# Performance work log

Measured on AMD Instinct MI355X. Metric: run time of the kernel, lower is better.

## Reference

```python
import jax
import jax.numpy as jnp
from jax import lax

D_MODEL = 1024
BATCH = 2
SEQ = 8192
DEPTH = 2

GRID_W = 64
CTX_LEN = 256
EPS = 1e-6

LSTM_HEADS = 4
LSTM_DIM = 128
LSTM_WIDTH = LSTM_HEADS * LSTM_DIM
LSTM_CONV = 5
LSTM_CHUNK = 128

ATTN_HEADS = 8
ATTN_KV_HEADS = 2
ATTN_GROUP = ATTN_HEADS // ATTN_KV_HEADS
ATTN_DIM = 64
ATTN_WINDOW = 128
ATTN_BLOCK = 128
ROPE_BASE = 10000.0

AB_SPLITS = (LSTM_WIDTH, LSTM_WIDTH, LSTM_WIDTH, LSTM_WIDTH, 4 * LSTM_HEADS,
             ATTN_HEADS * ATTN_DIM, ATTN_KV_HEADS * ATTN_DIM, ATTN_KV_HEADS * ATTN_DIM)
AB_IN = sum(AB_SPLITS)
AB_OFFSETS = tuple(sum(AB_SPLITS[:i + 1]) for i in range(len(AB_SPLITS) - 1))
AB_MIX = LSTM_WIDTH + ATTN_HEADS * ATTN_DIM

GM_CHUNK = 128
GM_GROUPS = 8
GM_HALF = 2 * D_MODEL

N_EXPERTS = 16
EC_FACTOR = 2
D_EXPERT = D_MODEL


def rmsnorm(x, g):
    xf = x.astype(jnp.float32)
    y = xf * lax.rsqrt(jnp.mean(xf * xf, axis=-1, keepdims=True) + EPS)
    return (y * g.astype(jnp.float32)).astype(x.dtype)


def layernorm(x, g, b):
    xf = x.astype(jnp.float32)
    mu = jnp.mean(xf, axis=-1, keepdims=True)
    var = jnp.mean(jnp.square(xf - mu), axis=-1, keepdims=True)
    return ((xf - mu) * lax.rsqrt(var + EPS) * g.astype(jnp.float32) + b.astype(jnp.float32)).astype(x.dtype)


def adaln(cond, w, b):
    m = jax.nn.silu(cond) @ w + b
    return jnp.split(m[..., None, :], 6, axis=-1)


def modulate(x, g, shift, scale):
    return rmsnorm(x, g) * (1 + scale) + shift


def axial_rope(n, dim):
    rows = n // GRID_W
    row = jnp.repeat(jnp.arange(rows), GRID_W).astype(jnp.float32)
    col = jnp.tile(jnp.arange(GRID_W), rows).astype(jnp.float32)
    nf = dim // 4
    inv = ROPE_BASE ** (-jnp.arange(nf, dtype=jnp.float32) / nf)
    ang = jnp.concatenate([row[:, None] * inv, col[:, None] * inv], axis=-1)
    return jnp.cos(ang), jnp.sin(ang)


def apply_rope(x, cos, sin):
    x1, x2 = jnp.split(x.astype(jnp.float32), 2, axis=-1)
    c = cos[None, :, None, :]
    s = sin[None, :, None, :]
    return jnp.concatenate([x1 * c - x2 * s, x2 * c + x1 * s], axis=-1).astype(x.dtype)


def centred_depthwise_conv(x, w):
    return lax.conv_general_dilated(
        x, w[:, None, :].astype(x.dtype), window_strides=(1,),
        padding=[(LSTM_CONV // 2, LSTM_CONV // 2)],
        dimension_numbers=('NWC', 'WIO', 'NWC'), feature_group_count=x.shape[-1])


def zero_state(batch):
    return (jnp.zeros((batch, LSTM_HEADS, LSTM_DIM, LSTM_DIM), jnp.float32),
            jnp.zeros((batch, LSTM_HEADS, LSTM_DIM), jnp.float32),
            jnp.zeros((batch, LSTM_HEADS), jnp.float32))


def mlstm_state_update(state, k, v, logi, logf):
    cm, nv, m = state
    b = jnp.cumsum(logf, axis=-1)
    g = b[..., -1]
    w = g[..., None] - b + logi
    m_new = jnp.maximum(g + m, jnp.max(w, axis=-1))
    decay = jnp.exp(g + m - m_new)
    wt = jnp.exp(w - m_new[..., None])
    c_new = decay[..., None, None] * cm + jnp.einsum('bhl,bhlv,bhlk->bhvk', wt, v, k)
    n_new = decay[..., None] * nv + jnp.einsum('bhl,bhlk->bhk', wt, k)
    return (c_new, n_new, m_new)


def mlstm_chunk(state, q, k, v, logi, logf):
    cm, nv, m = state
    length = q.shape[-2]
    b = jnp.cumsum(logf, axis=-1)
    order = jnp.tril(jnp.ones((length, length), bool))
    log_d = jnp.where(order, b[..., :, None] - b[..., None, :] + logi[..., None, :], -jnp.inf)
    log_inter = b + m[..., None]
    m_row = jnp.maximum(log_inter, jnp.max(log_d, axis=-1))
    s = jnp.einsum('bhqd,bhkd->bhqk', q, k) * jnp.exp(log_d - m_row[..., None])
    a = jnp.exp(log_inter - m_row)
    num = jnp.einsum('bhqk,bhkv->bhqv', s, v) + a[..., None] * jnp.einsum('bhvk,bhqk->bhqv', cm, q)
    den = jnp.sum(s, axis=-1) + a * jnp.einsum('bhk,bhqk->bhq', nv, q)
    h = num / jnp.maximum(jnp.abs(den), jnp.exp(-m_row))[..., None]
    return mlstm_state_update(state, k, v, logi, logf), h


def mlstm_scan(q, k, v, logi, logf, state0):
    bsz, heads, n, d = q.shape
    nc = n // LSTM_CHUNK

    def to_chunks(t):
        t = t.reshape(t.shape[:2] + (nc, LSTM_CHUNK) + t.shape[3:])
        return jnp.moveaxis(t, 2, 0)

    state, h = lax.scan(lambda st, xs: mlstm_chunk(st, *xs), state0,
                        tuple(to_chunks(t) for t in (q, k, v, logi, logf)))
    return jnp.moveaxis(h, 0, 2).reshape(bsz, heads, n, d), state


def mlstm_inputs(aq, ak, av, ag, conv_w, gate_b):
    bsz, n, _ = aq.shape
    qk = jax.nn.silu(centred_depthwise_conv(jnp.concatenate([aq, ak], axis=-1), conv_w))
    q, k = jnp.split(qk, 2, axis=-1)
    heads = lambda t: t.reshape(bsz, n, LSTM_HEADS, LSTM_DIM).transpose(0, 2, 1, 3).astype(jnp.float32)
    gates = (ag + gate_b).astype(jnp.float32).reshape(bsz, n, 4, LSTM_HEADS).transpose(2, 0, 3, 1)
    fwd = (gates[0], jax.nn.log_sigmoid(gates[1]))
    bwd = (gates[2], jax.nn.log_sigmoid(gates[3]))
    return heads(q), heads(k) * LSTM_DIM ** -0.5, heads(av), fwd, bwd


def mlstm_output(h, o, g):
    bsz, heads, n, d = h.shape
    h = h.transpose(0, 2, 1, 3)
    h = h * lax.rsqrt(jnp.mean(h * h, axis=-1, keepdims=True) + EPS)
    h = h.reshape(bsz, n, heads * d) * g.astype(jnp.float32)
    return (h * jax.nn.sigmoid(o.astype(jnp.float32))).astype(o.dtype)


def window_attn(q, k, v, kc, vc, sink):
    bsz, n = q.shape[0], q.shape[1]
    nb = n // ATTN_BLOCK
    nctx = kc.shape[1]
    qb = q.reshape(bsz, nb, ATTN_BLOCK, ATTN_KV_HEADS, ATTN_GROUP, ATTN_DIM)

    def windows(t):
        tp = jnp.pad(t, ((0, 0), (ATTN_BLOCK, ATTN_BLOCK), (0, 0), (0, 0)))
        tp = tp.reshape(bsz, nb + 2, ATTN_BLOCK, ATTN_KV_HEADS, ATTN_DIM)
        return jnp.concatenate([tp[:, :-2], tp[:, 1:-1], tp[:, 2:]], axis=2)

    kw, vw = windows(k), windows(v)
    qpos = jnp.arange(nb)[:, None] * ATTN_BLOCK + jnp.arange(ATTN_BLOCK)[None]
    kpos = jnp.arange(nb)[:, None] * ATTN_BLOCK - ATTN_BLOCK + jnp.arange(3 * ATTN_BLOCK)[None]
    valid = ((jnp.abs(qpos[:, :, None] - kpos[:, None, :]) <= ATTN_WINDOW)
             & (kpos[:, None, :] >= 0) & (kpos[:, None, :] < n))
    scale = ATTN_DIM ** -0.5
    s_loc = jnp.einsum('bnqgrd,bnkgd->bngrqk', qb, kw).astype(jnp.float32) * scale
    s_loc = jnp.where(valid[None, :, None, None], s_loc, -jnp.inf)
    s_ctx = jnp.einsum('bnqgrd,bcgd->bngrqc', qb, kc).astype(jnp.float32) * scale
    s_sink = jnp.broadcast_to(sink.reshape(ATTN_KV_HEADS, ATTN_GROUP).astype(jnp.float32)[None, None, :, :, None, None],
                              s_loc.shape[:-1] + (1,))
    p = jax.nn.softmax(jnp.concatenate([s_loc, s_ctx, s_sink], axis=-1), axis=-1).astype(v.dtype)
    w3 = 3 * ATTN_BLOCK
    out = (jnp.einsum('bngrqk,bnkgd->bnqgrd', p[..., :w3], vw)
           + jnp.einsum('bngrqc,bcgd->bnqgrd', p[..., w3:w3 + nctx], vc))
    return out.reshape(bsz, n, ATTN_HEADS * ATTN_DIM)


def context_attn(q, k, v, sink):
    bsz, nctx = q.shape[0], q.shape[1]
    qg = q.reshape(bsz, nctx, ATTN_KV_HEADS, ATTN_GROUP, ATTN_DIM)
    s = jnp.einsum('bqgrd,bkgd->bgrqk', qg, k).astype(jnp.float32) * ATTN_DIM ** -0.5
    s_sink = jnp.broadcast_to(sink.reshape(ATTN_KV_HEADS, ATTN_GROUP).astype(jnp.float32)[None, :, :, None, None],
                              s.shape[:-1] + (1,))
    p = jax.nn.softmax(jnp.concatenate([s, s_sink], axis=-1), axis=-1).astype(v.dtype)
    out = jnp.einsum('bgrqk,bkgd->bqgrd', p[..., :nctx], v)
    return out.reshape(bsz, nctx, ATTN_HEADS * ATTN_DIM)


def mixer_ab(hx, hc, ctx_needed, w_in, conv_w, gate_b, head_g, sink, w_out, cos, sin):
    bsz, n, _ = hx.shape
    nctx = hc.shape[1]
    aqx, akx, avx, aox, agx, bqx, bkx, bvx = jnp.split(hx @ w_in, AB_OFFSETS, axis=-1)
    aqc, akc, avc, aoc, agc, bqc, bkc, bvc = jnp.split(hc @ w_in, AB_OFFSETS, axis=-1)
    rev = lambda t: jnp.flip(t, axis=2)

    qx, kx, vx, fx, bx = mlstm_inputs(aqx, akx, avx, agx, conv_w, gate_b)
    qc, kc, vc, fc, bc = mlstm_inputs(aqc, akc, avc, agc, conv_w, gate_b)
    zero = zero_state(bsz)
    if ctx_needed:
        hcf, st_f = mlstm_scan(qc, kc, vc, fc[0], fc[1], zero)
        hcb, st_b = mlstm_scan(rev(qc), rev(kc), rev(vc), rev(bc[0]), rev(bc[1]), zero)
    else:
        st_f = mlstm_state_update(zero, kc, vc, fc[0], fc[1])
        st_b = mlstm_state_update(zero, rev(kc), rev(vc), rev(bc[0]), rev(bc[1]))
    hxf, _ = mlstm_scan(qx, kx, vx, fx[0], fx[1], st_f)
    hxb, _ = mlstm_scan(rev(qx), rev(kx), rev(vx), rev(bx[0]), rev(bx[1]), st_b)
    a_x = mlstm_output(hxf + rev(hxb), aox, head_g)

    q_lat = apply_rope(bqx.reshape(bsz, n, ATTN_HEADS, ATTN_DIM), cos, sin)
    k_lat = apply_rope(bkx.reshape(bsz, n, ATTN_KV_HEADS, ATTN_DIM), cos, sin)
    v_lat = bvx.reshape(bsz, n, ATTN_KV_HEADS, ATTN_DIM)
    k_ctx = bkc.reshape(bsz, nctx, ATTN_KV_HEADS, ATTN_DIM)
    v_ctx = bvc.reshape(bsz, nctx, ATTN_KV_HEADS, ATTN_DIM)
    b_x = window_attn(q_lat, k_lat, v_lat, k_ctx, v_ctx, sink)

    y_x = jnp.concatenate([a_x, b_x], axis=-1) @ w_out
    y_c = None
    if ctx_needed:
        a_c = mlstm_output(hcf + rev(hcb), aoc, head_g)
        b_c = context_attn(bqc.reshape(bsz, nctx, ATTN_HEADS, ATTN_DIM), k_ctx, v_ctx, sink)
        y_c = jnp.concatenate([a_c, b_c], axis=-1) @ w_out
    return y_x, y_c


def mixer_chunk_gmlp(h, w_in, ln_g, ln_b, w_s, b_s, w_out):
    bsz, n, _ = h.shape
    u, v = jnp.split(jax.nn.gelu(h @ w_in), 2, axis=-1)
    v = layernorm(v, ln_g, ln_b).reshape(bsz, n // GM_CHUNK, GM_CHUNK, GM_GROUPS, GM_HALF // GM_GROUPS)
    v = jnp.einsum('gpq,bnqgc->bnpgc', w_s, v) + b_s.T[None, None, :, :, None]
    return (u * v.reshape(bsz, n, GM_HALF)) @ w_out


def ec_moe(h, w_router, w_gate, w_up, w_down):
    n, d = h.shape[1], h.shape[2]
    cap = max(1, EC_FACTOR * n // N_EXPERTS)
    aff = jax.nn.softmax((h @ w_router).astype(jnp.float32), axis=-1)
    gate, idx = lax.top_k(jnp.swapaxes(aff, 1, 2), cap)
    xe = jax.vmap(lambda hb, ib: hb[ib])(h, idx)
    hid = jax.nn.silu(jnp.einsum('becd,edf->becf', xe, w_gate)) * jnp.einsum('becd,edf->becf', xe, w_up)
# ... rest of the reference not shown
```

## Files before the change

kernel.hip:

```cpp
#include <hip/hip_runtime.h>
#include <hip/hip_cooperative_groups.h>
#include <cstdio>
namespace cg = cooperative_groups;

#define DI __device__ __forceinline__
typedef unsigned short bf16_t;
using bf16x8 = __attribute__((ext_vector_type(8))) short;
using s16x4 = __attribute__((ext_vector_type(4))) short;
using f32x16 = __attribute__((ext_vector_type(16))) float;
#define MFMA(a, b, c) __builtin_amdgcn_mfma_f32_32x32x16_bf16((a), (b), (c), 0, 0, 0)

#ifndef COOP
#define COOP 1
#endif

constexpr int DM = 1024, NBAT = 2, SEQ = 8192, NTOK = NBAT * SEQ, CTXL = 256, NROW = NTOK + NBAT * CTXL;
constexpr int PLD = 2816;
constexpr int NSTEP = 66;
constexpr float EPS = 1e-6f;

constexpr size_t al256(size_t x) { return (x + 255) & ~(size_t)255; }
constexpr size_t O_BAR = 0;
constexpr size_t O_WIN = 16384;
constexpr size_t O_WOUT = O_WIN + al256((size_t)PLD * 1024 * 2);
// ... 260 lines not shown
      y.y = xv[i].y * rstd * g4.y * (1.f + c4.y) + s4.y;
      y.z = xv[i].z * rstd * g4.z * (1.f + c4.z) + s4.z;
      y.w = xv[i].w * rstd * g4.w * (1.f + c4.w) + s4.w;
      yv[i] = y;
      uint2 o; o.x = pack2(y.x, y.y); o.y = pack2(y.z, y.w);
      *(uint2*)(HA + (size_t)row * 1024 + col) = o;
    }
    if (MODE != 0) {
      float mine = 0.f;
#pragma unroll 1
      for (int e4 = 0; e4 < 16; e4 += 4) {
        float pe0 = 0.f, pe1 = 0.f, pe2 = 0.f, pe3 = 0.f;
#pragma unroll
        for (int i = 0; i < 4; ++i) {
          const float* wp = wt + e4 * 1024 + (i * 64 + lane) * 4;
          const float4 wa = *(const float4*)(wp), wb = *(const float4*)(wp + 1024), wc = *(const float4*)(wp + 2048), wd = *(const float4*)(wp + 3072);
          pe0 += yv[i].x * wa.x + yv[i].y * wa.y + yv[i].z * wa.z + yv[i].w * wa.w;
          pe1 += yv[i].x * wb.x + yv[i].y * wb.y + yv[i].z * wb.z + yv[i].w * wb.w;
          pe2 += yv[i].x * wc.x + yv[i].y * wc.y + yv[i].z * wc.z + yv[i].w * wc.w;
          pe3 += yv[i].x * wd.x + yv[i].y * wd.y + yv[i].z * wd.z + yv[i].w * wd.w;
        }
#pragma unroll
        for (int o = 32; o > 0; o >>= 1) {
          const float q0 = __shfl_xor(pe0, o), q1 = __shfl_xor(pe1, o), q2 = __shfl_xor(pe2, o), q3 = __shfl_xor(pe3, o);
          pe0 += q0; pe1 += q1; pe2 += q2; pe3 += q3;
        }
        const int el = (lane & 15) - e4;
        mine = el == 0 ? pe0 : (el == 1 ? pe1 : (el == 2 ? pe2 : (el == 3 ? pe3 : mine)));
      }
      const int e = lane & 15;
      if (MODE == 1) {
        float val = mine + p.ab_gate_b[e];
        if (((e >> 2) & 1) == 1) val = logsigf(val);
        if (lane < 16) ((float*)(p.ws + O_GL))[(size_t)row * 16 + lane] = val;
      } else {
        float mx = mine;
#pragma unroll
        for (int o = 8; o > 0; o >>= 1) mx = fmaxf(mx, __shfl_xor(mx, o));
        const float ex = expf(mine - mx);
        float sum = ex;
#pragma unroll
        for (int o = 8; o > 0; o >>= 1) sum += __shfl_xor(sum, o);
        if (lane < 16) ((float*)(p.ws + O_AFF))[((size_t)(row >> 13) * 16 + lane) * 8192 + (row & 8191)] = ex / sum;
        if (lane < 16) ((int*)(p.ws + O_INV))[(size_t)row * 16 + lane] = 0;
      }
    }
  }
}

template <bool DENSEA, class Epi>
DI void gemm_tile(const bf16_t* Abase, const unsigned (&aoff)[8], const bf16_t* Bbase, unsigned boff, int K, char* smem, Epi&& epi) {
  bf16_t* sA = (bf16_t*)smem;
  bf16_t* sB = sA + 256 * 72;
  const int t = tid(), lane = t & 63, w = t >> 6, wm = w >> 1, wn = w & 1, r = lane & 31, hh = lane >> 5;
  const int lrow = t >> 3, lcol = (t & 7) * 8;
  const unsigned bst = 32u * (unsigned)K;
  f32x16 acc[4][2];
#pragma unroll
  for (int i = 0; i < 4; ++i) { acc[i][0] = fzero(); acc[i][1] = fzero(); }
  uint4 A0, A1, A2, A3, A4, A5, A6, A7, B0, B1, B2, B3;
#define GLOADT(kn_) { \
    const bf16_t* Ak_ = Abase + (kn_); const bf16_t* Bk_ = Bbase + (kn_);     \
    if (DENSEA) { \
      A0 = *(const uint4*)(Ak_ + aoff[0]); A1 = *(const uint4*)((Ak_ + bst) + aoff[0]); A2 = *(const uint4*)((Ak_ + 2 * bst) + aoff[0]); A3 = *(const uint4*)((Ak_ + 3 * bst) + aoff[0]); \
      A4 = *(const uint4*)((Ak_ + 4 * bst) + aoff[0]); A5 = *(const uint4*)((Ak_ + 5 * bst) + aoff[0]); A6 = *(const uint4*)((Ak_ + 6 * bst) + aoff[0]); A7 = *(const uint4*)((Ak_ + 7 * bst) + aoff[0]); \
    } else { \
      A0 = *(const uint4*)(Ak_ + aoff[0]); A1 = *(const uint4*)(Ak_ + aoff[1]); A2 = *(const uint4*)(Ak_ + aoff[2]); A3 = *(const uint4*)(Ak_ + aoff[3]); \
      A4 = *(const uint4*)(Ak_ + aoff[4]); A5 = *(const uint4*)(Ak_ + aoff[5]); A6 = *(const uint4*)(Ak_ + aoff[6]); A7 = *(const uint4*)(Ak_ + aoff[7]); \
    } \
    B0 = *(const uint4*)(Bk_ + boff); B1 = *(const uint4*)((Bk_ + bst) + boff); B2 = *(const uint4*)((Bk_ + 2 * bst) + boff); B3 = *(const uint4*)((Bk_ + 3 * bst) + boff); }
  GLOADT(0)
  const int so = lrow * 72 + lcol;
  const bf16_t* cA = sA + (wm * 128 + r) * 72 + hh * 8;
  const bf16_t* cB = sB + (wn * 64 + r) * 72 + hh * 8;
  const int KT = K >> 6;
  for (int kt = 0; kt < KT; ++kt) {
    __syncthreads();
    *(uint4*)(sA + so) = A0; *(uint4*)(sA + so + 32 * 72) = A1; *(uint4*)(sA + so + 64 * 72) = A2; *(uint4*)(sA + so + 96 * 72) = A3;
    *(uint4*)(sA + so + 128 * 72) = A4; *(uint4*)(sA + so + 160 * 72) = A5; *(uint4*)(sA + so + 192 * 72) = A6; *(uint4*)(sA + so + 224 * 72) = A7;
    *(uint4*)(sB + so) = B0; *(uint4*)(sB + so + 32 * 72) = B1; *(uint4*)(sB + so + 64 * 72) = B2; *(uint4*)(sB + so + 96 * 72) = B3;
    __syncthreads();
    { const int kn = (kt + 1 < KT ? kt + 1 : kt) * 64; GLOADT(kn) }
    __builtin_amdgcn_sched_barrier(0);
#pragma unroll
    for (int ks = 0; ks < 4; ++ks) {
      const bf16x8 b0 = *(const bf16x8*)(cB + ks * 16), b1 = *(const bf16x8*)(cB + 32 * 72 + ks * 16);
#pragma unroll
      for (int mi = 0; mi < 4; ++mi) {
        const bf16x8 a = *(const bf16x8*)(cA + mi * 32 * 72 + ks * 16);
        acc[mi][0] = MFMA(a, b0, acc[mi][0]);
        acc[mi][1] = MFMA(a, b1, acc[mi][1]);
      }
      if (ks == 1) __builtin_amdgcn_sched_barrier(0);
    }
    __builtin_amdgcn_sched_barrier(0);
  }
#undef GLOADT
  epi(acc, wm * 128, wn * 64, r, hh);
}

struct TileWalk {
  int L, Lend, nl;
  DI TileWalk(int T, const char* smem) {
    const volatile unsigned* xw = (const volatile unsigned*)(smem + 73728);
    const int nloc = (int)xw[0], sb = (int)xw[2], rk = (int)xw[3];
    int G = (int)gridDim.x;
    asm volatile("" : "+s"(G));
    nl = nloc;
    L = (T * sb) / G + rk; Lend = (T * (sb + nloc)) / G;
  }
  DI bool valid() const { return L < Lend; }
  DI void next() { L += nl; }
  DI void get(int SM, int SN, int nsn, int& mt, int& nt) const {
    const int s = L / (SM * SN), wi = L % (SM * SN);
    mt = (s / nsn) * SM + wi / SN; nt = (s % nsn) * SN + wi % SN;
  }
};

template <class MakeEpi>
DI void gemm_dense(const bf16_t* A, const bf16_t* Bt, int M, int N, int K, int SM, int SN, char* smem, MakeEpi&& mk) {
  const int t = tid(), lrow = t >> 3, lcol = (t & 7) * 8;
  const int ntn = N >> 7, ntm = M >> 8;
  for (TileWalk tw(ntn * ntm, smem); tw.valid(); tw.next()) {
    int mt, nt; tw.get(SM, SN, ntn / SN, mt, nt);
    unsigned aoff[8];
#pragma unroll
    for (int i = 0; i < 8; ++i) aoff[i] = (unsigned)(lrow + 32 * i) * (unsigned)K + (unsigned)lcol;
    gemm_tile<true>(A + (size_t)mt * 256 * K, aoff, Bt + (size_t)(nt * 128) * K, (unsigned)lrow * (unsigned)K + (unsigned)lcol, K, smem, mk(mt * 256, nt * 128));
  }
}

DI void phase_prep2(const Params& p, char* smem) {
  bf16_t* T = (bf16_t*)smem;
  const bf16_t* P = (const bf16_t*)(p.ws + O_P);
  bf16_t* Qc = (bf16_t*)(p.ws + O_QC); bf16_t* Kc = (bf16_t*)(p.ws + O_KC);
  bf16_t* KT = (bf16_t*)(p.ws + O_KT); bf16_t* VT = (bf16_t*)(p.ws + O_VT);
  bf16_t* RQ = (bf16_t*)(p.ws + O_RQ); bf16_t* RK = (bf16_t*)(p.ws + O_RK);
  bf16_t* AVTX = (bf16_t*)(p.ws + O_AVTX); bf16_t* AVTC = (bf16_t*)(p.ws + O_AVTC);
  const int t = tid();
  for (int item = blockIdx.x; item < 132 * 6; item += gridDim.x) {
    const int sc = item / 6, part = item % 6;
    const bool isx = sc < 128;
    const int row0 = sc * 128;
    const int seq_lo = isx ? (sc >> 6) * 8192 : NTOK + ((sc - 128) >> 1) * 256;
    const int seq_hi = seq_lo + (isx ? 8192 : 256);
    if (part < 4) {
      const int h = part;
      const int col8 = t & 15, rsub = t >> 4;
      for (int pass = 0; pass < 3; ++pass) {
        if (pass == 2 && !isx) break;
        const int pcol = (pass == 0 ? 512 : (pass == 1 ? 1024 : 0)) + h * 128 + col8 * 8;
        float cw[5][8];
        if (pass != 1) {
#pragma unroll
          for (int j = 0; j < 5; ++j)
#pragma unroll
            for (int e = 0; e < 8; ++e) cw[j][e] = p.ab_conv_w[j * 1024 + (pass == 0 ? 512 : 0) + h * 128 + col8 * 8 + e];
        }
        for (int i = 0; i < 8; ++i) {
          const int rl = rsub + 16 * i, row = row0 + rl;
          uint4 o;
          if (pass == 1) {
            o = *(const uint4*)(P + (size_t)row * PLD + pcol);
          } else {
            float a[8];
#pragma unroll
            for (int e = 0; e < 8; ++e) a[e] = 0.f;
#pragma unroll
            for (int j = 0; j < 5; ++j) {
              const int rr = row + j - 2;
              if (rr >= seq_lo && rr < seq_hi) {
                const bf16x8 v = *(const bf16x8*)(P + (size_t)rr * PLD + pcol);
#pragma unroll
                for (int e = 0; e < 8; ++e) a[e] += cw[j][e] * bf2f((bf16_t)v[e]);
              }
            }
            const float scl = pass == 0 ? 0.08838834764831845f : 1.f;
// ... 154 lines not shown
      tmax = fmaxf(tmax, s[i]);
    }
    tmax = fmaxf(tmax, __shfl_xor(tmax, 32));
    const float mn = fmaxf(m, tmax), corr = __expf(m - mn);
    m = mn; l *= corr;
#pragma unroll
    for (int i = 0; i < 16; ++i) { o0[i] *= corr; o1[i] *= corr; }
#pragma unroll
    for (int i = 0; i < 16; ++i) { s[i] = __expf(s[i] - mn); l += s[i]; }
    const bf16x8 pf0 = pack8(s[0], s[1], s[2], s[3], s[4], s[5], s[6], s[7]);
    const bf16x8 pf1 = pack8(s[8], s[9], s[10], s[11], s[12], s[13], s[14], s[15]);
    o0 = MFMA(ldfrag2(vt, vt + 8), pf0, o0);
    o1 = MFMA(ldfrag2(vt + 32 * 40, vt + 32 * 40 + 8), pf0, o1);
    o0 = MFMA(ldfrag2(vt + 16, vt + 24), pf1, o0);
    o1 = MFMA(ldfrag2(vt + 32 * 40 + 16, vt + 32 * 40 + 24), pf1, o1);
    if (tile + 1 < ntile) { *(uint4*)(sKt + (cur ^ 1) * 32 * 72 + skoff) = gk; *(uint4*)(sVt + (cur ^ 1) * 64 * 40 + svoff) = gv; }
    __syncthreads();
  }
#undef ATT_LOAD
  l += __shfl_xor(l, 32);
  const float inv = 1.f / l;
  bf16_t* dst = MIX + qrow * 1024 + 512 + hq * 64;
#pragma unroll
  for (int q4 = 0; q4 < 4; ++q4) {
    const int d = 8 * q4 + 4 * hh;
    uint2 u;
    u.x = pack2(o0[4 * q4] * inv, o0[4 * q4 + 1] * inv); u.y = pack2(o0[4 * q4 + 2] * inv, o0[4 * q4 + 3] * inv);
    *(uint2*)(dst + d) = u;
    u.x = pack2(o1[4 * q4] * inv, o1[4 * q4 + 1] * inv); u.y = pack2(o1[4 * q4 + 2] * inv, o1[4 * q4 + 3] * inv);
    *(uint2*)(dst + 32 + d) = u;
  }
}

DI void mlstm_local_item(const Params& p, int item, char* smem) {
  float* gs = (float*)smem;
  float* wv = gs + 512;
  float* msc = wv + 256;
  int t_ = tid();
  asm volatile("" : "+v"(t_));
  const int t = t_, lane = t & 63, w = t >> 6, wm = w >> 1, wn = w & 1, r = lane & 31, hh = lane >> 5;
  const int bh = item / NSTEP, nc = item % NSTEP, b = bh >> 2, h = bh & 3;
  const int sc = nc < 2 ? 128 + b * 2 + nc : b * 64 + (nc - 2);
  const int row0 = sc * 128;
  const float* GL = (const float*)(p.ws + O_GL);
  const bf16_t* KT = (const bf16_t*)(p.ws + O_KT) + (size_t)(sc * 4 + h) * 16384;
  const bf16_t* VT = (const bf16_t*)(p.ws + O_VT) + (size_t)(sc * 4 + h) * 16384;
  char* sK = smem + 8192;
  char* sV = sK + 32768;
#pragma unroll
  for (int i = 0; i < 8; ++i) {
    const int q = t + 256 * i, row = q >> 4, cc = q & 15;
    const int so = row * 256 + ((cc ^ (row & 15)) << 4);
    *(uint4*)(sK + so) = *(const uint4*)(KT + row * 128 + cc * 8);
    *(uint4*)(sV + so) = *(const uint4*)(VT + row * 128 + cc * 8);
  }
  for (int i = t; i < 512; i += 256) { const int ty = i >> 7, s = i & 127; gs[i] = GL[(size_t)(row0 + s) * 16 + ty * 4 + h]; }
  __syncthreads();
  {
    const int dir = t >> 7, s = t & 127;
    float wval, tot = 0.f;
    if (dir == 0) {
      float bsum = 0.f;
      for (int j = 0; j < 128; ++j) { const float f = gs[128 + j]; tot += f; if (j <= s) bsum += f; }
      wval = tot - bsum + gs[s];
    } else {
      float pre = 0.f;
      for (int j = 0; j < 128; ++j) { const float f = gs[384 + j]; tot += f; if (j < s) pre += f; }
      wval = pre + gs[256 + s];
    }
    wv[dir * 128 + s] = wval;
    if (s == 0) msc[dir] = tot;
  }
  __syncthreads();
  {
    const int dir = t >> 7, s = t & 127;
    float mx = -INFINITY;
    for (int j = 0; j < 128; ++j) mx = fmaxf(mx, wv[dir * 128 + j]);
    const float wval = wv[dir * 128 + s];
    __syncthreads();
    wv[dir * 128 + s] = expf(wval - mx);
    if (s == 0) msc[2 + dir] = mx;
  }
  __syncthreads();
  float* DC = (float*)(p.ws + O_DC);
#pragma unroll 1
  for (int d = 0; d < 2; ++d) {
    f32x16 acc[2][2];
#pragma unroll
    for (int i = 0; i < 2; ++i)
#pragma unroll
      for (int j = 0; j < 2; ++j) acc[i][j] = fzero();
#pragma unroll 2
    for (int ks = 0; ks < 8; ++ks) {
      const int xo = ((ks * 2 + hh) ^ (r & 15)) << 4;
      const bf16x8 ra0 = *(const bf16x8*)(sV + (wm * 64 + r) * 256 + xo);
      const bf16x8 ra1 = *(const bf16x8*)(sV + (wm * 64 + 32 + r) * 256 + xo);
      const bf16x8 b0 = *(const bf16x8*)(sK + (wn * 64 + r) * 256 + xo);
      const bf16x8 b1 = *(const bf16x8*)(sK + (wn * 64 + 32 + r) * 256 + xo);
      const float* ww = wv + d * 128 + ks * 16 + hh * 8;
      const bf16x8 a0 = pack8(bf2f((bf16_t)ra0[0]) * ww[0], bf2f((bf16_t)ra0[1]) * ww[1], bf2f((bf16_t)ra0[2]) * ww[2], bf2f((bf16_t)ra0[3]) * ww[3],
                              bf2f((bf16_t)ra0[4]) * ww[4], bf2f((bf16_t)ra0[5]) * ww[5], bf2f((bf16_t)ra0[6]) * ww[6], bf2f((bf16_t)ra0[7]) * ww[7]);
      const bf16x8 a1 = pack8(bf2f((bf16_t)ra1[0]) * ww[0], bf2f((bf16_t)ra1[1]) * ww[1], bf2f((bf16_t)ra1[2]) * ww[2], bf2f((bf16_t)ra1[3]) * ww[3],
                              bf2f((bf16_t)ra1[4]) * ww[4], bf2f((bf16_t)ra1[5]) * ww[5], bf2f((bf16_t)ra1[6]) * ww[6], bf2f((bf16_t)ra1[7]) * ww[7]);
      acc[0][0] = MFMA(a0, b0, acc[0][0]);
      acc[0][1] = MFMA(a0, b1, acc[0][1]);
      acc[1][0] = MFMA(a1, b0, acc[1][0]);
      acc[1][1] = MFMA(a1, b1, acc[1][1]);
    }
    float* dst = DC + ((size_t)(bh * 2 + d) * NSTEP + nc) * 16384;
#pragma unroll
    for (int mi = 0; mi < 2; ++mi)
#pragma unroll
      for (int ni = 0; ni < 2; ++ni)
#pragma unroll
        for (int i = 0; i < 16; ++i)
          dst[(wm * 64 + mi * 32 + crow(i, hh)) * 128 + wn * 64 + ni * 32 + r] = acc[mi][ni][i];
  }
  {
    const int dir = t >> 7, k = t & 127;
    float s = 0.f;
    for (int s8 = 0; s8 < 16; ++s8) {
      const bf16x8 v = *(const bf16x8*)(sK + k * 256 + ((s8 ^ (k & 15)) << 4));
#pragma unroll
      for (int e = 0; e < 8; ++e) s += wv[dir * 128 + s8 * 8 + e] * bf2f((bf16_t)v[e]);
    }
    ((float*)(p.ws + O_DN))[((size_t)(bh * 2 + dir) * NSTEP + nc) * 128 + k] = s;
    if (k == 0) {
      ((float*)(p.ws + O_GSC))[(bh * 2 + dir) * NSTEP + nc] = msc[dir];
      ((float*)(p.ws + O_MLOC))[(bh * 2 + dir) * NSTEP + nc] = msc[2 + dir];
    }
  }
  __syncthreads();
}

DI int chain_nc(int dir, int i) { return dir == 0 ? i : (i < 2 ? 1 - i : 67 - i); }
template <int DIR>
DI void scan_chain_elems(const float* __restrict__ DCc, bf16_t* __restrict__ CSTc, const float* fa, const float* fb, int e, int epos) {
  float C = 0.f;
#pragma unroll
  for (int blk = 0; blk < 3; ++blk) {
    float v[22];
#pragma unroll
    for (int j = 0; j < 22; ++j) {
      const int i = blk * 22 + j;
      const int nc = DIR == 0 ? i : (i < 2 ? 1 - i : 67 - i);
      v[j] = DCc[(size_t)nc * 16384 + e];
    }
#pragma unroll
    for (int j = 0; j < 22; ++j) {
      const int i = blk * 22 + j;
      const int nc = DIR == 0 ? i : (i < 2 ? 1 - i : 67 - i);
      if (i >= 2) CSTc[(size_t)(nc - 2) * 16384 + epos] = f2bf(C);
      C = fa[i] * C + fb[i] * v[j];
    }
  }
}
DI void phase_scan(const Params& p, char* smem) {
  float* fa = (float*)smem;
  float* fb = fa + 66;
  const float* GSC = (const float*)(p.ws + O_GSC); const float* MLOC = (const float*)(p.ws + O_MLOC);
  const float* DC = (const float*)(p.ws + O_DC); const float* DN = (const float*)(p.ws + O_DN);
  bf16_t* CST = (bf16_t*)(p.ws + O_CST); float* NST = (float*)(p.ws + O_NST); float* MST = (float*)(p.ws + O_MST);
  const int t = tid();
  for (int item = blockIdx.x; item < 16 * 64 + 16; item += gridDim.x) {
    const int chain = item < 1024 ? (item >> 6) : (item - 1024), dir = chain & 1;
    __syncthreads();
    if (t < NSTEP) { const int nc = chain_nc(dir, t); fa[t] = GSC[chain * NSTEP + nc]; fb[t] = MLOC[chain * NSTEP + nc]; }
    __syncthreads();
    if (t == 0) {
      float m = 0.f;
      for (int i = 0; i < NSTEP; ++i) {
        if (i >= 2 && item >= 1024) MST[chain * 64 + chain_nc(dir, i) - 2] = m;
        const float g = fa[i], ml = fb[i];
        const float mn = fmaxf(g + m, ml);
        fa[i] = __expf(g + m - mn); fb[i] = __expf(ml - mn);
        m = mn;
      }
    }
    __syncthreads();
    if (item < 1024) {
      const int e = (item & 63) * 256 + t;
      const int ev = e >> 7, ek = e & 127;
      const int epos = ((((ev >> 5) * 8 + (ek >> 4)) * 64) + ((ek >> 3) & 1) * 32 + (ev & 31)) * 8 + (ek & 7);
      const float* DCc = DC + (size_t)chain * NSTEP * 16384;
      bf16_t* CSTc = CST + (size_t)chain * 64 * 16384;
      if (dir == 0) scan_chain_elems<0>(DCc, CSTc, fa, fb, e, epos);
      else scan_chain_elems<1>(DCc, CSTc, fa, fb, e, epos);
    } else if (t < 128) {
      const int k = t;
      float n = 0.f;
      for (int i = 0; i < NSTEP; ++i) {
        const int nc = chain_nc(dir, i);
        if (i >= 2) NST[((size_t)chain * 64 + (nc - 2)) * 128 + k] = n;
        n = fa[i] * n + fb[i] * DN[((size_t)chain * NSTEP + nc) * 128 + k];
      }
    }
  }
}

DI void mlstm_out_item(const Params& p, int item, char* smem) {
  float* gs = (float*)smem;
  float* bb = gs + 512;
  float* lib = bb + 256;
  float* mrow = lib + 256;
  float* aT = mrow + 256;
  float* nq = aT + 256;
  float* nst = nq + 256;
  char* sK = smem + 8192;
  char* sV = sK + 32768;
  int t_ = tid();
  asm volatile("" : "+v"(t_));
  const int t = t_, lane = t & 63, w = t >> 6, r = lane & 31, hh = lane >> 5;
  const int bh = item >> 6, c = item & 63, b = bh >> 2, h = bh & 3;
  const int sc = b * 64 + c, row0 = sc * 128;
  const float* GL = (const float*)(p.ws + O_GL);
  const bf16_t* Qc = (const bf16_t*)(p.ws + O_QC); const bf16_t* Kc = (const bf16_t*)(p.ws + O_KC);
  const bf16_t* VT = (const bf16_t*)(p.ws + O_VT) + (size_t)(sc * 4 + h) * 16384;
  const bf16_t* P = (const bf16_t*)(p.ws + O_P);
  const float* MST = (const float*)(p.ws + O_MST);
  bf16_t* MIX = (bf16_t*)(p.ws + O_HA);
#pragma unroll
  for (int i = 0; i < 8; ++i) {
    const int q = t + 256 * i, row = q >> 4, cc = q & 15;
    const int so = row * 256 + ((cc ^ (row & 15)) << 4);
    *(uint4*)(sK + so) = *(const uint4*)(Kc + (size_t)(row0 + row) * 512 + h * 128 + cc * 8);
    *(uint4*)(sV + so) = *(const uint4*)(VT + row * 128 + cc * 8);
  }
  for (int i = t; i < 512; i += 256) { const int ty = i >> 7, s = i & 127; gs[i] = GL[(size_t)(row0 + s) * 16 + ty * 4 + h]; }
  {
    const int dir = t >> 7, k = t & 127;
    nst[t] = ((const float*)(p.ws + O_NST))[((size_t)(bh * 2 + dir) * 64 + c) * 128 + k];
  }
  __syncthreads();
  {
    const int dir = t >> 7, s = t & 127;
    float bsum = 0.f;
    if (dir == 0) { for (int j = 0; j <= s; ++j) bsum += gs[128 + j]; }
    else { for (int j = s; j < 128; ++j) bsum += gs[384 + j]; }
    bb[t] = bsum;
    lib[t] = gs[dir * 256 + s] - bsum;
    const bf16_t* qr = Qc + (size_t)(row0 + s) * 512 + h * 128;
    float acc = 0.f;
    for (int k8 = 0; k8 < 16; ++k8) {
      const bf16x8 v = ldfrag(qr + k8 * 8);
#pragma unroll
      for (int e = 0; e < 8; ++e) acc += nst[dir * 128 + k8 * 8 + e] * bf2f((bf16_t)v[e]);
    }
    nq[t] = acc;
  }
  __syncthreads();
  {
    const int dir = t >> 7, s = t & 127;
    float pm = -INFINITY;
    if (dir == 0) { for (int j = 0; j <= s; ++j) pm = fmaxf(pm, lib[j]); }
    else { for (int j = s; j < 128; ++j) pm = fmaxf(pm, lib[128 + j]); }
    const float m_in = MST[(bh * 2 + dir) * 64 + c];
    const float mr = bb[t] + fmaxf(m_in, pm);
    mrow[t] = mr;
    aT[t] = expf(bb[t] + m_in - mr);
  }
  __syncthreads();
  const int tl = w * 32 + r;
  const bf16_t* qrow = Qc + (size_t)(row0 + tl) * 512 + h * 128 + hh * 8;
  bf16x8 qf[8];
#pragma unroll
  for (int ks = 0; ks < 8; ++ks) qf[ks] = ldfrag(qrow + ks * 16);
  const int swz = r & 15;
// ... 105 lines not shown
    const float* a = AFF + (size_t)item * 8192;
    for (int i = t; i < 8192; i += 256) vals[i + (i >> 5)] = __float_as_uint(a[i]);
    unsigned prefix = 0, remaining = 1024;
    for (int pass = 0; pass < 4; ++pass) {
      const int shift = 24 - 8 * pass;
      hist[t] = 0;
      __syncthreads();
      const unsigned mask = pass == 0 ? 0u : (0xFFFFFFFFu << (shift + 8));
      for (int i = t; i < 8192; i += 256) {
        const unsigned u = vals[i + (i >> 5)];
        if ((u & mask) == (prefix & mask)) atomicAdd(&hist[(u >> shift) & 255], 1u);
      }
      __syncthreads();
      {
        unsigned above = 0;
        for (int bin = t + 1; bin < 256; ++bin) above += hist[bin];
        const unsigned mineh = hist[t];
        if (above < remaining && above + mineh >= remaining) {
          misc[0] = prefix | ((unsigned)t << shift);
          misc[1] = remaining - above;
        }
      }
      __syncthreads();
      prefix = misc[0]; remaining = misc[1];
      __syncthreads();
    }
    const unsigned T = prefix, need_eq = remaining;
    unsigned cg_ = 0, ce = 0;
    for (int j = 0; j < 32; ++j) {
      const int n = t * 32 + j;
      const unsigned u = vals[n + (n >> 5)];
      cg_ += u > T; ce += u == T;
    }
    cntg[t] = cg_; cnte[t] = ce;
    __syncthreads();
    unsigned pg = 0, pe = 0;
    for (int j = 0; j < t; ++j) { pg += cntg[j]; pe += cnte[j]; }
    for (int j = 0; j < 32; ++j) {
      const int n = t * 32 + j;
      const unsigned u = vals[n + (n >> 5)];
      if (u > T) { IDX[item * 1024 + pg] = n; GATE[item * 1024 + pg] = __uint_as_float(u); INV[((size_t)(item >> 4) * 8192 + n) * 16 + (item & 15)] = (int)pg + 1; ++pg; }
      else if (u == T) {
        if (pe < need_eq) { const unsigned slot = 1024 - need_eq + pe; IDX[item * 1024 + slot] = n; GATE[item * 1024 + slot] = __uint_as_float(u); INV[((size_t)(item >> 4) * 8192 + n) * 16 + (item & 15)] = (int)slot + 1; }
        ++pe;
      }
    }
    __syncthreads();
  }
}

DI void phase_stats(const Params& p, char* smem) {
  float* red = (float*)smem;
  const bf16_t* GVT = (const bf16_t*)(p.ws + O_GVT);
  float* PART = (float*)(p.ws + O_STATS);
  const int t = tid(), qq = t & 31, cg_ = t >> 5;
  for (int item = blockIdx.x; item < 1024; item += gridDim.x) {
    const int chunk = item >> 3, cgrp = item & 7;
    const bf16_t* base = GVT + ((size_t)chunk * 2048 + cgrp * 256) * 128 + qq * 4;
    float s[4] = {0.f, 0.f, 0.f, 0.f}, s2[4] = {0.f, 0.f, 0.f, 0.f};
#pragma unroll 8
    for (int c = cg_; c < 256; c += 8) {
      const s16x4 v = *(const s16x4*)(base + (size_t)c * 128);
#pragma unroll
      for (int e = 0; e < 4; ++e) { const float f = bf2f((bf16_t)v[e]); s[e] += f; s2[e] += f * f; }
    }
#pragma unroll
    for (int e = 0; e < 4; ++e) { red[(cg_ * 128 + qq * 4 + e) * 2] = s[e]; red[(cg_ * 128 + qq * 4 + e) * 2 + 1] = s2[e]; }
    __syncthreads();
    if (t < 128) {
      float a = 0.f, b2 = 0.f;
      for (int g = 0; g < 8; ++g) { a += red[(g * 128 + t) * 2]; b2 += red[(g * 128 + t) * 2 + 1]; }
      PART[((size_t)item * 128 + t) * 2] = a;
      PART[((size_t)item * 128 + t) * 2 + 1] = b2;
    }
    __syncthreads();
  }
}
DI void phase_spatial(const Params& p, char* smem) {
  float* smu = (float*)smem;
  float* srs = smu + 128;
  const bf16_t* GVT = (const bf16_t*)(p.ws + O_GVT); const bf16_t* U = (const bf16_t*)(p.ws + O_U);
  const float* PART = (const float*)(p.ws + O_STATS);
  bf16_t* UV = (bf16_t*)(p.ws + O_UV);
  for (int item = blockIdx.x; item < 1024; item += gridDim.x) {
    int t_ = tid();
    const int t = t_, lane = t & 63, w = t >> 6, r = lane & 31, hh = lane >> 5;
    const int chunk = item >> 3, g = item & 7;
    if (t < 128) {
      float a = 0.f, b2 = 0.f;
#pragma unroll
      for (int j = 0; j < 8; ++j) { a += PART[((size_t)(chunk * 8 + j) * 128 + t) * 2]; b2 += PART[((size_t)(chunk * 8 + j) * 128 + t) * 2 + 1]; }
      const float mu = a * (1.f / 2048.f);
      const float var = fmaxf(b2 * (1.f / 2048.f) - mu * mu, 0.f);
      smu[t] = mu; srs[t] = rsqrtf(var + EPS);
    }
    __syncthreads();
    const float* Ws = p.gm_w_s + (size_t)g * 16384;
    f32x16 acc[2][4];
#pragma unroll
    for (int i = 0; i < 4; ++i) { acc[0][i] = fzero(); acc[1][i] = fzero(); }
    const int cA = g * 256 + w * 64 + r, cB = cA + 32;
    const float lgA = p.gm_ln_g[cA], lbA = p.gm_ln_b[cA], lgB = p.gm_ln_g[cB], lbB = p.gm_ln_b[cB];
    const bf16_t* vA = GVT + ((size_t)chunk * 2048 + cA) * 128 + hh * 8;
    const bf16_t* vB = GVT + ((size_t)chunk * 2048 + cB) * 128 + hh * 8;
    for (int ks = 0; ks < 8; ++ks) {
      const bf16x8 ra = ldfrag(vA + ks * 16), rbv = ldfrag(vB + ks * 16);
      const float* mu = smu + ks * 16 + hh * 8; const float* rs = srs + ks * 16 + hh * 8;
      const bf16x8 aA = pack8((bf2f((bf16_t)ra[0]) - mu[0]) * rs[0] * lgA + lbA, (bf2f((bf16_t)ra[1]) - mu[1]) * rs[1] * lgA + lbA,
                              (bf2f((bf16_t)ra[2]) - mu[2]) * rs[2] * lgA + lbA, (bf2f((bf16_t)ra[3]) - mu[3]) * rs[3] * lgA + lbA,
                              (bf2f((bf16_t)ra[4]) - mu[4]) * rs[4] * lgA + lbA, (bf2f((bf16_t)ra[5]) - mu[5]) * rs[5] * lgA + lbA,
                              (bf2f((bf16_t)ra[6]) - mu[6]) * rs[6] * lgA + lbA, (bf2f((bf16_t)ra[7]) - mu[7]) * rs[7] * lgA + lbA);
      const bf16x8 aB = pack8((bf2f((bf16_t)rbv[0]) - mu[0]) * rs[0] * lgB + lbB, (bf2f((bf16_t)rbv[1]) - mu[1]) * rs[1] * lgB + lbB,
                              (bf2f((bf16_t)rbv[2]) - mu[2]) * rs[2] * lgB + lbB, (bf2f((bf16_t)rbv[3]) - mu[3]) * rs[3] * lgB + lbB,
                              (bf2f((bf16_t)rbv[4]) - mu[4]) * rs[4] * lgB + lbB, (bf2f((bf16_t)rbv[5]) - mu[5]) * rs[5] * lgB + lbB,
                              (bf2f((bf16_t)rbv[6]) - mu[6]) * rs[6] * lgB + lbB, (bf2f((bf16_t)rbv[7]) - mu[7]) * rs[7] * lgB + lbB);
#pragma unroll
      for (int pb = 0; pb < 4; ++pb) {
        const float* wp = Ws + (pb * 32 + r) * 128 + ks * 16 + hh * 8;
        const float4 w0 = *(const float4*)wp, w1 = *(const float4*)(wp + 4);
        const bf16x8 bw = pack8(w0.x, w0.y, w0.z, w0.w, w1.x, w1.y, w1.z, w1.w);
        acc[0][pb] = MFMA(aA, bw, acc[0][pb]);
        acc[1][pb] = MFMA(aB, bw, acc[1][pb]);
      }
    }
#pragma unroll
    for (int pb = 0; pb < 4; ++pb) {
      const int pp = pb * 32 + r;
      const float bs = p.gm_b_s[g * 128 + pp];
      const size_t rowo = ((size_t)chunk * 128 + pp) * 2048 + g * 256 + w * 64 + 4 * hh;
#pragma unroll
      for (int cb = 0; cb < 2; ++cb)
#pragma unroll
        for (int q4 = 0; q4 < 4; ++q4) {
          const size_t o = rowo + cb * 32 + 8 * q4;
          const s16x4 uu = *(const s16x4*)(U + o);
          uint2 st;
          st.x = pack2(bf2f((bf16_t)uu[0]) * (acc[cb][pb][4 * q4] + bs), bf2f((bf16_t)uu[1]) * (acc[cb][pb][4 * q4 + 1] + bs));
          st.y = pack2(bf2f((bf16_t)uu[2]) * (acc[cb][pb][4 * q4 + 2] + bs), bf2f((bf16_t)uu[3]) * (acc[cb][pb][4 * q4 + 3] + bs));
          *(uint2*)(UV + o) = st;
        }
    }
    __syncthreads();
  }
}

struct EpiBf16 {
  bf16_t* dst; int ld;
  DI void operator()(f32x16 (&acc)[4][2], int mb, int nb, int r, int hh) const {
#pragma unroll
    for (int mi = 0; mi < 4; ++mi)
#pragma unroll
      for (int ni = 0; ni < 2; ++ni)
#pragma unroll
        for (int i = 0; i < 16; ++i)
          dst[(size_t)(mb + mi * 32 + crow(i, hh)) * ld + nb + ni * 32 + r] = f2bf(acc[mi][ni][i]);
  }
};
struct EpiRes {
  float* out; const float* base; const float* gate;
  DI void operator()(f32x16 (&acc)[4][2], int mb, int nb, int r, int hh) const {
#pragma unroll
    for (int ni = 0; ni < 2; ++ni) {
      const int n = nb + ni * 32 + r;
      const float gt = gate[n];
#pragma unroll
      for (int mi = 0; mi < 4; ++mi) {
        const unsigned o0 = (unsigned)(mb + mi * 32 + 4 * hh) * 1024u + (unsigned)n;
#pragma unroll
        for (int q4 = 0; q4 < 4; ++q4) {
          const float b0 = base[o0 + (8 * q4 + 0) * 1024], b1 = base[o0 + (8 * q4 + 1) * 1024], b2 = base[o0 + (8 * q4 + 2) * 1024], b3 = base[o0 + (8 * q4 + 3) * 1024];
          out[o0 + (8 * q4 + 0) * 1024] = b0 + gt * acc[mi][ni][4 * q4];
          out[o0 + (8 * q4 + 1) * 1024] = b1 + gt * acc[mi][ni][4 * q4 + 1];
          out[o0 + (8 * q4 + 2) * 1024] = b2 + gt * acc[mi][ni][4 * q4 + 2];
          out[o0 + (8 * q4 + 3) * 1024] = b3 + gt * acc[mi][ni][4 * q4 + 3];
          __builtin_amdgcn_sched_barrier(0);
        }
      }
    }
  }
};
struct EpiGelu {
  bf16_t* U; bf16_t* GVT; int m0, n0;
  DI void operator()(f32x16 (&acc)[4][2], int mb, int nb, int r, int hh) const {
    if (n0 < 2048) {
#pragma unroll
      for (int mi = 0; mi < 4; ++mi)
#pragma unroll
        for (int ni = 0; ni < 2; ++ni)
#pragma unroll
          for (int i = 0; i < 16; ++i)
            U[(size_t)(m0 + mb + mi * 32 + crow(i, hh)) * 2048 + n0 + nb + ni * 32 + r] = f2bf(geluf(acc[mi][ni][i]));
    } else {
#pragma unroll
      for (int mi = 0; mi < 4; ++mi) {
        const int mrow = m0 + mb + mi * 32;
        const int chunk = mrow >> 7, q0 = mrow & 127;
#pragma unroll
        for (int ni = 0; ni < 2; ++ni) {
          const int cc = n0 - 2048 + nb + ni * 32 + r;
          bf16_t* d = GVT + ((size_t)chunk * 2048 + cc) * 128 + q0 + 4 * hh;
#pragma unroll
          for (int q4 = 0; q4 < 4; ++q4) {
            uint2 u;
// ... 346 lines not shown
```

Baseline: 2.028 ms.

## Store DC chunk states in bf16, stage gMLP spatial weights in LDS, raise MFMA priority

Three unrelated changes. The per-chunk LSTM state contributions (DC) are now written and read as bf16 instead of fp32, halving that workspace traffic between the chunk phase and the scan at some cost in precision. The gMLP spatial-mix phase converts its fp32 weight slice to bf16 once into swizzled shared memory and reuses it across items with the same group, instead of reloading and repacking from global memory for every MFMA. The GEMM main loop also raises wave priority around its MFMA block with s_setprio.

```diff
diff --git a/kernel.hip b/kernel.hip
--- a/kernel.hip
+++ b/kernel.hip
@@ -366,6 +366,7 @@
     __syncthreads();
     { const int kn = (kt + 1 < KT ? kt + 1 : kt) * 64; GLOADT(kn) }
     __builtin_amdgcn_sched_barrier(0);
+    __builtin_amdgcn_s_setprio(1);
 #pragma unroll
     for (int ks = 0; ks < 4; ++ks) {
       const bf16x8 b0 = *(const bf16x8*)(cB + ks * 16), b1 = *(const bf16x8*)(cB + 32 * 72 + ks * 16);
@@ -377,6 +378,7 @@
       }
       if (ks == 1) __builtin_amdgcn_sched_barrier(0);
     }
+    __builtin_amdgcn_s_setprio(0);
     __builtin_amdgcn_sched_barrier(0);
   }
 #undef GLOADT
@@ -697,7 +699,7 @@
     if (s == 0) msc[2 + dir] = mx;
   }
   __syncthreads();
-  float* DC = (float*)(p.ws + O_DC);
+  bf16_t* DC = (bf16_t*)(p.ws + O_DC);
 #pragma unroll 1
   for (int d = 0; d < 2; ++d) {
     f32x16 acc[2][2];
@@ -722,14 +724,14 @@
       acc[1][0] = MFMA(a1, b0, acc[1][0]);
       acc[1][1] = MFMA(a1, b1, acc[1][1]);
     }
-    float* dst = DC + ((size_t)(bh * 2 + d) * NSTEP + nc) * 16384;
+    bf16_t* dst = DC + ((size_t)(bh * 2 + d) * NSTEP + nc) * 16384;
 #pragma unroll
     for (int mi = 0; mi < 2; ++mi)
 #pragma unroll
       for (int ni = 0; ni < 2; ++ni)
 #pragma unroll
         for (int i = 0; i < 16; ++i)
-          dst[(wm * 64 + mi * 32 + crow(i, hh)) * 128 + wn * 64 + ni * 32 + r] = acc[mi][ni][i];
+          dst[(wm * 64 + mi * 32 + crow(i, hh)) * 128 + wn * 64 + ni * 32 + r] = f2bf(acc[mi][ni][i]);
   }
   {
     const int dir = t >> 7, k = t & 127;
@@ -750,7 +752,7 @@
 
 DI int chain_nc(int dir, int i) { return dir == 0 ? i : (i < 2 ? 1 - i : 67 - i); }
 template <int DIR>
-DI void scan_chain_elems(const float* __restrict__ DCc, bf16_t* __restrict__ CSTc, const float* fa, const float* fb, int e, int epos) {
+DI void scan_chain_elems(const bf16_t* __restrict__ DCc, bf16_t* __restrict__ CSTc, const float* fa, const float* fb, int e, int epos) {
   float C = 0.f;
 #pragma unroll
   for (int blk = 0; blk < 3; ++blk) {
@@ -759,7 +761,7 @@
     for (int j = 0; j < 22; ++j) {
       const int i = blk * 22 + j;
       const int nc = DIR == 0 ? i : (i < 2 ? 1 - i : 67 - i);
-      v[j] = DCc[(size_t)nc * 16384 + e];
+      v[j] = bf2f(DCc[(size_t)nc * 16384 + e]);
     }
 #pragma unroll
     for (int j = 0; j < 22; ++j) {
@@ -774,7 +776,7 @@
   float* fa = (float*)smem;
   float* fb = fa + 66;
   const float* GSC = (const float*)(p.ws + O_GSC); const float* MLOC = (const float*)(p.ws + O_MLOC);
-  const float* DC = (const float*)(p.ws + O_DC); const float* DN = (const float*)(p.ws + O_DN);
+  const bf16_t* DC = (const bf16_t*)(p.ws + O_DC); const float* DN = (const float*)(p.ws + O_DN);
   bf16_t* CST = (bf16_t*)(p.ws + O_CST); float* NST = (float*)(p.ws + O_NST); float* MST = (float*)(p.ws + O_MST);
   const int t = tid();
   for (int item = blockIdx.x; item < 16 * 64 + 16; item += gridDim.x) {
@@ -797,7 +799,7 @@
       const int e = (item & 63) * 256 + t;
       const int ev = e >> 7, ek = e & 127;
       const int epos = ((((ev >> 5) * 8 + (ek >> 4)) * 64) + ((ek >> 3) & 1) * 32 + (ev & 31)) * 8 + (ek & 7);
-      const float* DCc = DC + (size_t)chain * NSTEP * 16384;
+      const bf16_t* DCc = DC + (size_t)chain * NSTEP * 16384;
       bf16_t* CSTc = CST + (size_t)chain * 64 * 16384;
       if (dir == 0) scan_chain_elems<0>(DCc, CSTc, fa, fb, e, epos);
       else scan_chain_elems<1>(DCc, CSTc, fa, fb, e, epos);
@@ -1069,6 +1071,8 @@
   const bf16_t* GVT = (const bf16_t*)(p.ws + O_GVT); const bf16_t* U = (const bf16_t*)(p.ws + O_U);
   const float* PART = (const float*)(p.ws + O_STATS);
   bf16_t* UV = (bf16_t*)(p.ws + O_UV);
+  char* sW = smem + 1024;
+  int g_staged = -1;
   for (int item = blockIdx.x; item < 1024; item += gridDim.x) {
     int t_ = tid();
     const int t = t_, lane = t & 63, w = t >> 6, r = lane & 31, hh = lane >> 5;
@@ -1081,8 +1085,18 @@
       const float var = fmaxf(b2 * (1.f / 2048.f) - mu * mu, 0.f);
       smu[t] = mu; srs[t] = rsqrtf(var + EPS);
     }
-    __syncthreads();
-    const float* Ws = p.gm_w_s + (size_t)g * 16384;
+    if (g != g_staged) {
+      const float* Wg = p.gm_w_s + (size_t)g * 16384;
+#pragma unroll
+      for (int i = 0; i < 8; ++i) {
+        const int q = t + 256 * i, row = q >> 4, cc = q & 15;
+        const float4 w0 = *(const float4*)(Wg + row * 128 + cc * 8), w1 = *(const float4*)(Wg + row * 128 + cc * 8 + 4);
+        uint4 o; o.x = pack2(w0.x, w0.y); o.y = pack2(w0.z, w0.w); o.z = pack2(w1.x, w1.y); o.w = pack2(w1.z, w1.w);
+        *(uint4*)(sW + row * 256 + ((cc ^ (row & 15)) << 4)) = o;
+      }
+      g_staged = g;
+    }
+    __syncthreads();
     f32x16 acc[2][4];
 #pragma unroll
     for (int i = 0; i < 4; ++i) { acc[0][i] = fzero(); acc[1][i] = fzero(); }
@@ -1103,9 +1117,7 @@
                               (bf2f((bf16_t)rbv[6]) - mu[6]) * rs[6] * lgB + lbB, (bf2f((bf16_t)rbv[7]) - mu[7]) * rs[7] * lgB + lbB);
 #pragma unroll
       for (int pb = 0; pb < 4; ++pb) {
-        const float* wp = Ws + (pb * 32 + r) * 128 + ks * 16 + hh * 8;
-        const float4 w0 = *(const float4*)wp, w1 = *(const float4*)(wp + 4);
-        const bf16x8 bw = pack8(w0.x, w0.y, w0.z, w0.w, w1.x, w1.y, w1.z, w1.w);
+        const bf16x8 bw = *(const bf16x8*)(sW + (pb * 32 + r) * 256 + (((ks * 2 + hh) ^ (r & 15)) << 4));
         acc[0][pb] = MFMA(aA, bw, acc[0][pb]);
         acc[1][pb] = MFMA(aB, bw, acc[1][pb]);
       }
```

After: 1.982 ms. 1.02x faster.
